# Optimization experiments

Measured on AMD Instinct MI355X. Metric: run time of the kernel, lower is better.

## Reference

```python
import math
import jax
import jax.numpy as jnp
from jax import lax

D_MODEL = 1024
BATCH = 4
SEQ = 4096
DEPTH = 4
DEC_BATCH = 2
DEC_SEQ = 16384

N_EVEN = (DEPTH + 1) // 2
N_ODD = DEPTH // 2
MIX_WIDTH = D_MODEL
S5_WIDTH = D_MODEL // 2
S5_GROUP = 16
S5_GROUPS = S5_WIDTH // S5_GROUP
S5_STATE = 64
RW_WIDTH = D_MODEL // 2
RW_HEAD = 64
RW_HEADS = RW_WIDTH // RW_HEAD
RW_LORA = 32
RW_DECAY_SCALE = math.exp(-0.5)
RW_GN_EPS = 64e-5
EVEN_IN = 2 * S5_WIDTH + 4 * RW_WIDTH + 2 * RW_LORA
EVEN_SPLITS = (S5_WIDTH, 2 * S5_WIDTH, 2 * S5_WIDTH + RW_WIDTH, 2 * S5_WIDTH + 2 * RW_WIDTH, 2 * S5_WIDTH + 3 * RW_WIDTH, 2 * S5_WIDTH + 4 * RW_WIDTH, 2 * S5_WIDTH + 4 * RW_WIDTH + RW_LORA)
HY_WIDTH = D_MODEL
HY_ORDER = 2
HY_BANDS = 16
HY_EMB = 1 + 2 * HY_BANDS
HY_HIDDEN = 64
HY_FAST_DECAY = 0.3
HY_SLOW_DECAY = 1.5
HY_DECAY_TARGET = 1e-2
LN_EPS = 1e-5
DN_ALPHA = (2 * DEPTH) ** 0.25
DN_BETA = (8 * DEPTH) ** -0.25


def layer_norm(x, g, b):
    xf = x.astype(jnp.float32)
    mean = jnp.mean(xf, -1, keepdims=True)
    var = jnp.mean(jnp.square(xf - mean), -1, keepdims=True)
    y = (xf - mean) * lax.rsqrt(var + LN_EPS) * g.astype(jnp.float32) + b.astype(jnp.float32)
    return y.astype(x.dtype)


def token_shift(x, mu):
    xp = jnp.pad(x, ((0, 0), (1, 1), (0, 0)))
    return x + mu * (0.5 * (xp[:, :-2] + xp[:, 2:]) - x)


def short_conv3(x, w, b):
    xp = jnp.pad(x, ((0, 0), (1, 1), (0, 0)))
    return xp[:, :-2] * w[0] + xp[:, 1:-1] * w[1] + xp[:, 2:] * w[2] + b


def diagonal_linear_scan(lam_bar, drive):
    decay = jnp.broadcast_to(lam_bar, (drive.shape[0], 1) + lam_bar.shape)

    def combine(left, right):
        a_l, b_l = left
        a_r, b_r = right
        return a_l * a_r, a_r * b_l + b_r

    _, states = lax.associative_scan(combine, (decay, drive), axis=0)
    return states


def s5_branch(u, p, i):
    f32 = jnp.float32
    bsz, L, _ = u.shape
    uf = u.astype(f32)
    b_mat = lax.complex(p["s5_b_re"][i].astype(f32), p["s5_b_im"][i].astype(f32))
    ug = uf.reshape(bsz, L, S5_GROUPS, S5_GROUP).astype(jnp.complex64)
    bu = jnp.einsum("blgp,gnp->lbgn", ug, b_mat)
    y = uf * p["s5_d"][i].astype(f32)
    for d in range(2):
        lam = lax.complex(p["s5_lambda_re"][i][d].astype(f32), p["s5_lambda_im"][i][d].astype(f32))
        dt = jnp.exp(p["s5_log_step"][i][d].astype(f32))[:, None]
        lam_bar = jnp.exp(lam * dt)
        drive = bu * ((lam_bar - 1.0) / lam)
        if d == 1:
            drive = jnp.flip(drive, 0)
        states = diagonal_linear_scan(lam_bar, drive)
        if d == 1:
            states = jnp.flip(states, 0)
        c_mat = lax.complex(p["s5_c_re"][i][d].astype(f32), p["s5_c_im"][i][d].astype(f32))
        y = y + jnp.einsum("lbgn,gpn->blgp", states, c_mat).real.reshape(bsz, L, S5_WIDTH)
    y = jax.nn.gelu(y)
    return y * jax.nn.sigmoid(y @ p["s5_glu_w"][i].astype(f32) + p["s5_glu_b"][i].astype(f32))


def rwkv7_scan(r, w, k, v, kk, b):
    bsz, L, H, N = r.shape

    def step(S, inp):
        r_t, w_t, k_t, v_t, kk_t, b_t = inp
        sa = jnp.einsum("bhvk,bhk->bhv", S, -kk_t)
        S = S * w_t[:, :, None, :] + sa[..., None] * b_t[:, :, None, :] + v_t[..., None] * k_t[:, :, None, :]
        y = jnp.einsum("bhvk,bhk->bhv", S, r_t)
        return S, y

    S0 = jnp.zeros((bsz, H, N, N), jnp.float32)
    xs = (jnp.moveaxis(r, 1, 0), jnp.moveaxis(w, 1, 0), jnp.moveaxis(k, 1, 0),
          jnp.moveaxis(v, 1, 0), jnp.moveaxis(kk, 1, 0), jnp.moveaxis(b, 1, 0))
    _, ys = lax.scan(step, S0, xs)
    return jnp.moveaxis(ys, 0, 1)


def rwkv7_branch(r, k, v, wd, ad, p, i):
    f32 = jnp.float32
    bsz, L, _ = r.shape
    hs = (bsz, L, RW_HEADS, RW_HEAD)
    mu = p["rw_mu_rkv"][i].astype(f32)
    mu_l = p["rw_mu_lora"][i].astype(f32)
    r = token_shift(r.astype(f32), mu[0])
    k = token_shift(k.astype(f32), mu[1])
    v = token_shift(v.astype(f32), mu[2])
    wt = jnp.tanh(token_shift(wd.astype(f32), mu_l[0]))
    at = token_shift(ad.astype(f32), mu_l[1])
    kk = (k * p["rw_k_k"][i].astype(f32)).reshape(hs)
    kk = kk / jnp.maximum(jnp.sqrt(jnp.sum(kk * kk, -1, keepdims=True)), 1e-12)
    rh = r.reshape(hs)
    vh = v.reshape(hs)
    k_a = p["rw_k_a"][i].astype(f32)
    outs = []
    for d in range(2):
        decay = jnp.exp(-RW_DECAY_SCALE * jax.nn.sigmoid(p["rw_w0"][i][d].astype(f32) + wt @ p["rw_w_up"][i][d].astype(f32)))
        a = jax.nn.sigmoid(p["rw_a0"][i][d].astype(f32) + at @ p["rw_a_up"][i].astype(f32))
        k_d = (k * (1.0 + (a - 1.0) * k_a)).reshape(hs)
        b_d = kk * a.reshape(hs)
        seq = (rh, decay.reshape(hs), k_d, vh, kk, b_d)
        if d == 1:
            seq = tuple(jnp.flip(t, 1) for t in seq)
        y_d = rwkv7_scan(*seq)
        outs.append(jnp.flip(y_d, 1) if d == 1 else y_d)
    y = outs[0] + outs[1]
    mean = jnp.mean(y, -1, keepdims=True)
    var = jnp.mean(jnp.square(y - mean), -1, keepdims=True)
    y = ((y - mean) * lax.rsqrt(var + RW_GN_EPS)).reshape(bsz, L, RW_WIDTH)
    y = y * p["rw_lnx_w"][i].astype(f32) + p["rw_lnx_b"][i].astype(f32)
    bonus = jnp.sum(rh * k.reshape(hs) * p["rw_r_k"][i].astype(f32), -1, keepdims=True) * vh
    return y + bonus.reshape(bsz, L, RW_WIDTH)


def even_mixer(x, p, i):
    f32 = jnp.float32
    proj = x @ p["ev_w_in"][i]
    u_a, z_a, r, k, v, z_b, wd, ad = jnp.split(proj, EVEN_SPLITS, axis=-1)
    y_a = s5_branch(u_a, p, i) * jax.nn.silu(z_a.astype(f32))
    y_b = rwkv7_branch(r, k, v, wd, ad, p, i) * jax.nn.silu(z_b.astype(f32))
    y = jnp.concatenate([y_a, y_b], axis=-1).astype(x.dtype)
    return y @ p["ev_w_out"][i]


def hyena_filters(L, p, i):
    f32 = jnp.float32
    t = jnp.linspace(0.0, 1.0, L, dtype=f32)[:, None]
    w = 2.0 * math.pi * jnp.arange(L, dtype=f32)[:, None] / L
    f = jnp.linspace(1e-4, HY_BANDS - 1, HY_BANDS, dtype=f32)[None, :]
    z = jnp.concatenate([t, jnp.cos(f * w), -jnp.sin(f * w)], axis=-1)
    freq = p["hy_f_freq"][i].astype(f32)
    h = jnp.sin(freq * (z @ p["hy_f_w1"][i].astype(f32) + p["hy_f_b1"][i].astype(f32)))
    h = jnp.sin(freq * (h @ p["hy_f_w2"][i].astype(f32) + p["hy_f_b2"][i].astype(f32)))
    h = (h @ p["hy_f_w3"][i].astype(f32)).reshape(L, 2, HY_ORDER, HY_WIDTH)
    deltas = jnp.abs(jnp.linspace(math.log(HY_DECAY_TARGET) / HY_SLOW_DECAY, math.log(HY_DECAY_TARGET) / HY_FAST_DECAY, HY_WIDTH, dtype=f32))
    h = h * jnp.exp(-t * deltas)[:, None, None, :]
    h = h * lax.rsqrt(jnp.sum(h * h, axis=(0, 1), keepdims=True))
    g = jnp.concatenate([h[:, 0], jnp.zeros((1, HY_ORDER, HY_WIDTH), f32), jnp.flip(h[1:, 1], 0)], axis=0)
    return jnp.fft.rfft(g, axis=0)


def hyena_mixer(x, p, i):
    f32 = jnp.float32
    bsz, L, _ = x.shape
    proj = x @ p["hy_w_in"][i]
    streams = short_conv3(proj[..., :3 * HY_WIDTH].astype(f32), p["hy_short_w"][i].astype(f32), p["hy_short_b"][i].astype(f32))
    v, x1, x2 = jnp.split(streams, 3, axis=-1)
    gate = proj[..., 3 * HY_WIDTH:].astype(f32)
    g_hat = hyena_filters(L, p, i)
    f_bias = p["hy_f_bias"][i].astype(f32)
    z = v
    for o, x_o in enumerate((x1, x2)):
        zc = jnp.fft.irfft(jnp.fft.rfft(z, n=2 * L, axis=1) * g_hat[:, o], n=2 * L, axis=1)[:, :L]
        z = x_o * (zc + z * f_bias[o])
    y = (z * jax.nn.silu(gate)).astype(x.dtype)
    return y @ p["hy_w_out"][i]


def encoder_trunk(x, p):
    for layer in range(DEPTH):
        i = layer // 2
        if layer % 2 == 0:
            f = even_mixer(x, p, i)
        else:
            f = hyena_mixer(x, p, i)
        x = layer_norm(DN_ALPHA * x + f, p["ln_g"][layer], p["ln_b"][layer])
    return x


def setup_inputs(seed: int = 0) -> dict:
    key = jax.random.key(seed)
    ks = iter(jax.random.split(key, 40))
    f32 = jnp.float32

    def nrm(shape, scale):
        return scale * jax.random.normal(next(ks), shape, f32)

    def unif(shape, lo, hi):
        return jax.random.uniform(next(ks), shape, f32, minval=lo, maxval=hi)

    NE, NO, G, N, P = N_EVEN, N_ODD, S5_GROUPS, S5_STATE, S5_GROUP
    return {
        "x_prompt": nrm((BATCH, SEQ, D_MODEL), 1.0),
        "x_sample": nrm((DEC_BATCH, DEC_SEQ, D_MODEL), 1.0),
        "ev_w_in": nrm((NE, D_MODEL, EVEN_IN), D_MODEL ** -0.5),
        "ev_w_out": nrm((NE, MIX_WIDTH, D_MODEL), DN_BETA * MIX_WIDTH ** -0.5),
        "s5_lambda_re": -0.5 * (1.0 + nrm((NE, 2, G, N), 0.02)),
        "s5_lambda_im": math.pi * jnp.arange(N, dtype=f32) + nrm((NE, 2, G, N), 0.01),
        "s5_log_step": unif((NE, 2, G), math.log(1e-3), math.log(1e-1)),
        "s5_b_re": nrm((NE, G, N, P), (2 * P) ** -0.5),
        "s5_b_im": nrm((NE, G, N, P), (2 * P) ** -0.5),
        "s5_c_re": nrm((NE, 2, G, P, N), (2 * N) ** -0.5),
        "s5_c_im": nrm((NE, 2, G, P, N), (2 * N) ** -0.5),
        "s5_d": nrm((NE, S5_WIDTH), 1.0),
        "s5_glu_w": nrm((NE, S5_WIDTH, S5_WIDTH), S5_WIDTH ** -0.5),
        "s5_glu_b": nrm((NE, S5_WIDTH), 0.01),
        "rw_mu_rkv": unif((NE, 3, RW_WIDTH), 0.0, 1.0),
        "rw_mu_lora": unif((NE, 2, RW_LORA), 0.0, 1.0),
        "rw_w0": jnp.linspace(-4.0, 2.0, RW_WIDTH, dtype=f32) + nrm((NE, 2, RW_WIDTH), 0.1),
        "rw_w_up": nrm((NE, 2, RW_LORA, RW_WIDTH), 0.1 * RW_LORA ** -0.5),
        "rw_a0": nrm((NE, 2, RW_WIDTH), 0.1),
        "rw_a_up": nrm((NE, RW_LORA, RW_WIDTH), 0.1 * RW_LORA ** -0.5),
        "rw_k_k": 0.85 + nrm((NE, RW_WIDTH), 0.02),
        "rw_k_a": 1.0 + nrm((NE, RW_WIDTH), 0.02),
# ... rest of the reference not shown
```

## Files before the change

### kernel.hip

```cpp
#include <hip/hip_runtime.h>
#include <hip/hip_cooperative_groups.h>
#include <cstdio>
#include <cstdint>
namespace cg = cooperative_groups;

#ifndef ONE_LAUNCH
#define ONE_LAUNCH 1
#endif

#define DEVI __device__ __forceinline__
constexpr int NT = 512;
constexpr int T = 49152;
constexpr int TPROMPT = 16384;
constexpr int LDS_BYTES = 133120;
constexpr int NPH_EVEN = 11, NPH_ODD = 6;
constexpr int NPHASES = 2 * (NPH_EVEN + NPH_ODD);

typedef __attribute__((ext_vector_type(8))) short bf16x8;
typedef __attribute__((ext_vector_type(4))) float f32x4;
typedef unsigned short ushort_t;
typedef float f32x2 __attribute__((ext_vector_type(2)));

struct Params { const float* in[38]; float* out; unsigned char* ws; int ph_lo; int ph_hi; };

// ... 16 lines not shown
constexpr size_t OFF_Z1 = OFF_GS + 256 * 2 * GS_PER;
constexpr size_t OFF_XB_ODD = 4 * SZ1;
constexpr size_t OFF_H2 = OFF_XB_ODD + SZ1;

DEVI int tidx() { int t = threadIdx.x; asm volatile("" : "+v"(t)); return t; }
DEVI int bidx() { int b = blockIdx.x; asm volatile("" : "+r"(b)); return __builtin_amdgcn_readfirstlane(b); }
DEVI ushort_t f2bf(float f) { unsigned u = __float_as_uint(f); u += 0x7fffu + ((u >> 16) & 1u); return (ushort_t)(u >> 16); }
DEVI float bf2f(ushort_t h) { return __uint_as_float(((unsigned)h) << 16); }
DEVI unsigned pack2(float a, float b) { return (unsigned)f2bf(a) | ((unsigned)f2bf(b) << 16); }
DEVI float wsum(float v) {
#pragma unroll
  for (int m = 32; m >= 1; m >>= 1) v += __shfl_xor(v, m);
  return v;
}
DEVI void wave_sync() { __builtin_amdgcn_fence(__ATOMIC_RELEASE, "wavefront"); __builtin_amdgcn_wave_barrier(); __builtin_amdgcn_fence(__ATOMIC_ACQUIRE, "wavefront"); }
DEVI void seq_of(int tok, int& s0, int& L) {
  if (tok < TPROMPT) { s0 = tok & ~4095; L = 4096; } else { s0 = TPROMPT + ((tok - TPROMPT) & ~16383); L = 16384; }
}
struct XSrc { const float* xp; const float* xs; const float* xo; };
DEVI XSrc xsrc(const Params& p) {
  XSrc x; x.xp = p.in[I_XP]; x.xs = p.in[I_XS]; x.xo = p.out;
  asm volatile("" : "+r"(x.xp), "+r"(x.xs), "+r"(x.xo));
  return x;
}
DEVI const float* xrow(const XSrc& x, int layer, int tok) {
  if (layer == 0) return tok < TPROMPT ? x.xp + (size_t)tok * 1024 : x.xs + (size_t)(tok - TPROMPT) * 1024;
  return x.xo + (size_t)tok * 1024;
}
DEVI float sigmoidf_(float x) { return 1.f / (1.f + expf(-x)); }
DEVI float fast_sigmoid(float x) { return __builtin_amdgcn_rcpf(1.f + __builtin_amdgcn_exp2f(-1.4426950408889634f * x)); }
// ... 248 lines not shown
  pg8::gemm_phase<Epi>((PG8_LAS unsigned char*)lds, g, S, E);
  __syncthreads();
}

__device__ void xb_convert(const Params& p, ushort_t* XB) {
  const size_t n4 = (size_t)T * 1024 / 4, np4 = (size_t)TPROMPT * 1024 / 4;
  const float4* xp = (const float4*)p.in[I_XP]; const float4* xs = (const float4*)p.in[I_XS];
  for (size_t e = (size_t)bidx() * NT + tidx(); e < n4; e += (size_t)gridDim.x * NT) {
    const float4 v = e < np4 ? xp[e] : xs[e - np4];
    ((uint2*)XB)[e] = uint2{pack2(v.x, v.y), pack2(v.z, v.w)};
  }
}
__device__ void zero_fill(ushort_t* dst, size_t n) {
  for (size_t e = (size_t)bidx() * NT + tidx(); e < n / 8; e += (size_t)gridDim.x * NT) ((uint4*)dst)[e] = uint4{0, 0, 0, 0};
}
__device__ void hy_transpose(const ushort_t* __restrict__ PH3, ushort_t* __restrict__ Y, unsigned char* lds) {
  ushort_t* tile = (ushort_t*)lds;
  const int tid = tidx(), r = tid >> 3, c8 = (tid & 7) * 8;
  for (int t = bidx(); t < (T / 64) * 16; t += gridDim.x) {
    const int tok0 = (t >> 4) * 64, c0 = (t & 15) * 64;
    int s0, L; seq_of(tok0, s0, L);
    const uint4 v = *(const uint4*)(PH3 + (size_t)s0 * 1024 + (size_t)(c0 + r) * L + (tok0 - s0) + c8);
    __syncthreads();
    *(uint4*)(tile + r * 72 + c8) = v;
    __syncthreads();
    unsigned o[4];
#pragma unroll
    for (int e = 0; e < 4; ++e) o[e] = (unsigned)tile[(c8 + 2 * e) * 72 + r] | ((unsigned)tile[(c8 + 2 * e + 1) * 72 + r] << 16);
    *(uint4*)(Y + (size_t)(tok0 + r) * 1024 + c0 + c8) = uint4{o[0], o[1], o[2], o[3]};
  }
}

__device__ void ln_phase(const Params& p, int layer, const ushort_t* __restrict__ F, ushort_t* __restrict__ XB, bool dry = false) {
  const int lane = tidx() & 63, gw = bidx() * (NT / 64) + (tidx() >> 6), nw = gridDim.x * (NT / 64);
  const float alpha = 1.681792830507429f;
  const float4* g4 = (const float4*)(p.in[I_LNG] + layer * 1024);
  const float4* b4 = (const float4*)(p.in[I_LNB] + layer * 1024);
  const XSrc xs_ = xsrc(p);
  for (int row0 = gw; row0 < T / 2; row0 += nw) {
    float4 v[2][4];
#pragma unroll
    for (int h = 0; h < 2; ++h) {
      const int row = row0 + h * (T / 2);
      const float4* x4 = (const float4*)xrow(xs_, layer, row);
      const uint2* f2 = (const uint2*)(F + (size_t)row * 1024);
#pragma unroll
      for (int e = 0; e < 4; ++e) {
        const float4 a = x4[lane + 64 * e];
        const uint2 fw = f2[lane + 64 * e];
        const float4 f = float4{__uint_as_float(fw.x << 16), __uint_as_float(fw.x & 0xffff0000u), __uint_as_float(fw.y << 16), __uint_as_float(fw.y & 0xffff0000u)};
        v[h][e] = float4{alpha * a.x + f.x, alpha * a.y + f.y, alpha * a.z + f.z, alpha * a.w + f.w};
      }
    }
#pragma unroll
    for (int h = 0; h < 2; ++h) {
      const int row = row0 + h * (T / 2);
      float s = 0.f;
#pragma unroll
      for (int e = 0; e < 4; ++e) s += v[h][e].x + v[h][e].y + v[h][e].z + v[h][e].w;
      const float mean = wsum(s) * (1.f / 1024.f);
      float q = 0.f;
#pragma unroll
      for (int e = 0; e < 4; ++e) {
        v[h][e].x -= mean; v[h][e].y -= mean; v[h][e].z -= mean; v[h][e].w -= mean;
        q += v[h][e].x * v[h][e].x + v[h][e].y * v[h][e].y + v[h][e].z * v[h][e].z + v[h][e].w * v[h][e].w;
      }
      const float rs = rsqrtf(wsum(q) * (1.f / 1024.f) + 1e-5f);
      float4* o4 = (float4*)(p.out + (size_t)row * 1024);
#pragma unroll
      for (int e = 0; e < 4; ++e) {
        const float4 g = g4[lane + 64 * e], b = b4[lane + 64 * e];
        const float4 o = float4{v[h][e].x * rs * g.x + b.x, v[h][e].y * rs * g.y + b.y, v[h][e].z * rs * g.z + b.z, v[h][e].w * rs * g.w + b.w};
        if (!dry) o4[lane + 64 * e] = o;
        if (XB) ((uint2*)(XB + (size_t)row * 1024))[lane + 64 * e] = uint2{pack2(o.x, o.y), pack2(o.z, o.w)};
      }
    }
  }
}

struct cplx { float x, y; };
DEVI cplx cmul(cplx a, cplx b) { return cplx{a.x * b.x - a.y * b.y, a.x * b.y + a.y * b.x}; }
DEVI void s5_consts(const Params& p, int i, int d, int g, int n, cplx& lb, cplx& coef) {
  const int idx = ((i * 2 + d) * 32 + g) * 64 + n;
  const float lre = p.in[I_LRE][idx], lim = p.in[I_LIM][idx];
  const float dt = expf(p.in[I_LSTEP][(i * 2 + d) * 32 + g]);
  const float mag = expf(lre * dt);
  float sn, cs; sincosf(lim * dt, &sn, &cs);
  lb = cplx{mag * cs, mag * sn};
  const float nr = lb.x - 1.f, ni = lb.y, den = 1.f / (lre * lre + lim * lim);
  coef = cplx{(nr * lre + ni * lim) * den, (ni * lre - nr * lim) * den};
}
// ... 126 lines not shown
          wave_sync();
          f32x4 acc{0.f, 0.f, 0.f, 0.f};
#pragma unroll
          for (int kk = 0; kk < 4; ++kk) {
            bf16x8 a = *(const bf16x8*)(X + (lane & 15) * 136 + kk * 32 + (lane >> 4) * 8);
            acc = __builtin_amdgcn_mfma_f32_16x16x32_bf16(a, cf[kk], acc, 0, 0, 0);
          }
          wave_sync();
#pragma unroll
          for (int r = 0; r < 4; ++r) {
            const int tl = tb * 16 + (lane >> 4) * 4 + r;
            const size_t o = (size_t)(q * 256 + sb * 64 + tl) * 512 + g * 16 + pcol;
            if (d == 0) YS[o] = acc[r] + dd * U[tl * 16 + pcol];
            else {
              const float yv = ysp[r] + acc[r];
              YG[(size_t)(q * 256 + sb * 64 + tl) * 1024 + 512 + g * 16 + pcol] = f2bf(gelu_tanh(yv));
            }
          }
        }
      }
    }
  }
}

struct RwConst { float mur, muk, muv, mul, w0, a0, kk, ka; };
struct RwRow { float r, k, v, l; };
DEVI RwRow rw_load_row(const ushort_t* PRW, int tok, int s0, int L, int h, int lane) {
  RwRow o{0.f, 0.f, 0.f, 0.f};
  if (tok >= s0 && tok < s0 + L) {
    const ushort_t* row = PRW + (size_t)tok * 2112;
    const int cc = h * 64 + lane;
// ... 28 lines not shown

template <int NS>
DEVI void rw_prologue_blk(const RwRow* R, int lane, const RwConst& c, const bf16x8* BF, int dir, ushort_t* LTm,
                          float* Wd, float* KKd, float* BBd, float* KDd, float* RRd, float* VVd) {
#pragma unroll
  for (int e = 0; e < NS; ++e) {
    const RwRow& rm = R[e]; const RwRow& rc = R[e + 1]; const RwRow& rn = R[e + 2];
    const float rr = rc.r + c.mur * (0.5f * (rm.r + rn.r) - rc.r);
    const float kx = rc.k + c.muk * (0.5f * (rm.k + rn.k) - rc.k);
    const float vv = rc.v + c.muv * (0.5f * (rm.v + rn.v) - rc.v);
    float ll = rc.l + c.mul * (0.5f * (rm.l + rn.l) - rc.l);
    ll = lane < 32 ? fast_tanh(ll) : ll;
    RRd[e * 64 + lane] = rr; VVd[e * 64 + lane] = vv; KDd[e * 64 + lane] = kx;
    LTm[e * 72 + lane] = f2bf(ll);
  }
  wave_sync();
  {
    const int row = lane & (NS - 1), kq8 = (lane >> 4) * 8;
    const bf16x8 aw = *(const bf16x8*)(LTm + row * 72 + kq8);
    const bf16x8 aa = *(const bf16x8*)(LTm + row * 72 + 32 + kq8);
#pragma unroll
    for (int nt = 0; nt < 4; ++nt) {
      const f32x4 z = {0.f, 0.f, 0.f, 0.f};
      const f32x4 dw = __builtin_amdgcn_mfma_f32_16x16x32_bf16(aw, BF[(dir * 4 + nt) * 64 + lane], z, 0, 0, 0);
      const f32x4 da = __builtin_amdgcn_mfma_f32_16x16x32_bf16(aa, BF[(8 + nt) * 64 + lane], z, 0, 0, 0);
      if ((lane >> 4) < NS / 4) {
#pragma unroll
        for (int r = 0; r < 4; ++r) {
          const int o = ((lane >> 4) * 4 + r) * 64 + nt * 16 + (lane & 15);
          Wd[o] = dw[r]; BBd[o] = da[r];
        }
      }
    }
  }
  wave_sync();
#pragma unroll
  for (int e = 0; e < NS; ++e) {
    const float accw = c.w0 + Wd[e * 64 + lane], acca = c.a0 + BBd[e * 64 + lane], kx = KDd[e * 64 + lane];
    const float dec = __builtin_amdgcn_exp2f(-0.8750387749145276f * fast_sigmoid(accw));
    const float a = fast_sigmoid(acca);
    const float kkr = kx * c.kk;
    const float ss = wsum_fast(kkr * kkr);
    const float kkn = kkr * __builtin_amdgcn_rsqf(fmaxf(ss, 1e-24f));
    Wd[e * 64 + lane] = dec; KKd[e * 64 + lane] = kkn; BBd[e * 64 + lane] = kkn * a; KDd[e * 64 + lane] = kx * (1.f + (a - 1.f) * c.ka);
  }
}
DEVI void rw_fill_bf(const Params& p, int i, int h, bf16x8* BF, int tid, int nthr = NT) {
  for (int e = tid; e < 768; e += nthr) {
    const int which = e >> 8, nt = (e >> 6) & 3, l = e & 63;
    const int n = nt * 16 + (l & 15), k0 = (l >> 4) * 8;
// ... 43 lines not shown
    c.mur = p.in[I_MURKV][(i * 3 + 0) * 512 + cc]; c.muk = p.in[I_MURKV][(i * 3 + 1) * 512 + cc]; c.muv = p.in[I_MURKV][(i * 3 + 2) * 512 + cc];
    c.mul = p.in[I_MULORA][i * 64 + lane];
    c.w0 = p.in[I_W0][(i * 2 + dir) * 512 + cc]; c.a0 = p.in[I_A0][(i * 2 + dir) * 512 + cc];
    c.kk = p.in[I_KK][i * 512 + cc]; c.ka = p.in[I_KA][i * 512 + cc];
    const size_t it = ((size_t)(q * 8 + h) * 2 + dir);
    int sq0, sqL; seq_of(q * 256, sq0, sqL);
    float* Op = CH + it * 8192 + (role ? 0 : 4096);
    f32x2 S2[8][4];
    int diag = (role && vq == kq) ? 1 : 0;
    asm volatile("" : "+v"(diag));
#pragma unroll
    for (int r = 0; r < 8; ++r)
#pragma unroll
      for (int jj = 0; jj < 4; ++jj) S2[r][jj] = f32x2{(diag && (2 * jj == r)) ? 1.f : 0.f, (diag && (2 * jj + 1 == r)) ? 1.f : 0.f};
    const float vsel = role ? 0.f : 1.f;
    for (int blk = 0; blk < 32; ++blk) {
      {
        RwRow R[6];
#pragma unroll
        for (int j = 0; j < 6; ++j) {
          const int st = blk * 8 + role * 4 + j - 1;
          R[j] = rw_load_row(PRW, dir ? (q * 256 + 255 - st) : (q * 256 + st), sq0, sqL, h, lane);
        }
        {
          const int s = role * 4;
          rw_prologue_blk<4>(R, lane, c, BF, dir, LTm, Wd + s * 64, KKd + s * 64, BBd + s * 64, KDd + s * 64, RRd + s * 64, VVd + s * 64);
        }
      }
      __syncthreads();
#pragma unroll 2
      for (int s = 0; s < 8; ++s) {
        f32x2 kk2[4], w2[4], b2[4], kd2[4], vv2[4];
        RW_LOAD8(kk2, KKd + s * 64 + 8 * kq);
        RW_LOAD8(vv2, VVd + s * 64 + 8 * vq);
        RW_LOAD8(w2, Wd + s * 64 + 8 * kq);
        RW_LOAD8(b2, BBd + s * 64 + 8 * kq);
        RW_LOAD8(kd2, KDd + s * 64 + 8 * kq);
        float sa[8];
#pragma unroll
        for (int r = 0; r < 8; ++r) {
          f32x2 a = S2[r][0] * kk2[0];
          a = S2[r][1] * kk2[1] + a; a = S2[r][2] * kk2[2] + a; a = S2[r][3] * kk2[3] + a;
          sa[r] = -red8(a.x + a.y);
        }
#pragma unroll
        for (int r = 0; r < 8; ++r) {
          const float vr = ((r & 1) ? vv2[r >> 1].y : vv2[r >> 1].x) * vsel;
          const f32x2 sa2 = f32x2{sa[r], sa[r]}, v2 = f32x2{vr, vr};
#pragma unroll
          for (int jj = 0; jj < 4; ++jj) S2[r][jj] = S2[r][jj] * w2[jj] + sa2 * b2[jj] + v2 * kd2[jj];
        }
      }
      __syncthreads();
    }
#pragma unroll
    for (int r = 0; r < 8; ++r) {
      float* dst = Op + (8 * vq + r) * 64 + 8 * kq;
      *(float4*)dst = float4{S2[r][0].x, S2[r][0].y, S2[r][1].x, S2[r][1].y};
      *(float4*)(dst + 4) = float4{S2[r][2].x, S2[r][2].y, S2[r][3].x, S2[r][3].y};
    }
  }
}

__device__ void rwkv_scan3(const Params& p, int i, unsigned char* lds, bool dry = false) {
  const ushort_t* PRW = (const ushort_t*)(p.ws + OFF_PRW);
  float* CH = (float*)(p.ws + OFF_PS5);
  float* YR = (float*)(p.ws + OFF_YS);
  const int tid = tidx(), lane = tid & 63, wave = tid >> 6;
// ... 18 lines not shown
    const int cc = h * 64 + lane;
    c.mur = p.in[I_MURKV][(i * 3 + 0) * 512 + cc]; c.muk = p.in[I_MURKV][(i * 3 + 1) * 512 + cc]; c.muv = p.in[I_MURKV][(i * 3 + 2) * 512 + cc];
    c.mul = p.in[I_MULORA][i * 64 + lane];
    c.w0 = p.in[I_W0][(i * 2 + dir) * 512 + cc]; c.a0 = p.in[I_A0][(i * 2 + dir) * 512 + cc];
    c.kk = p.in[I_KK][i * 512 + cc]; c.ka = p.in[I_KA][i * 512 + cc];
    const size_t it = ((size_t)(q * 8 + h) * 2 + dir);
    int sq0, sqL; seq_of(q * 256, sq0, sqL);
    const float* Qp = CH + it * 8192 + 4096;
    f32x2 S2[8][4];
#pragma unroll
    for (int r = 0; r < 8; ++r) {
      const float* src = Qp + (8 * vq + r) * 64 + 8 * kq;
      const float4 a = *(const float4*)src, b = *(const float4*)(src + 4);
      S2[r][0] = f32x2{a.x, a.y}; S2[r][1] = f32x2{a.z, a.w}; S2[r][2] = f32x2{b.x, b.y}; S2[r][3] = f32x2{b.z, b.w};
    }
    for (int blk = 0; blk < 32; ++blk) {
      {
        RwRow R[10];
#pragma unroll
        for (int j = 0; j < 10; ++j) {
          const int st = blk * 8 + j - 1;
          R[j] = rw_load_row(PRW, dir ? (q * 256 + 255 - st) : (q * 256 + st), sq0, sqL, h, lane);
        }
        rw_prologue_blk<8>(R, lane, c, BF, dir, LTm, Wd, KKd, BBd, KDd, RRd, VVd);
      }
      wave_sync();
#pragma unroll 2
      for (int s = 0; s < 8; ++s) {
        f32x2 kk2[4], w2[4], b2[4], kd2[4], vv2[4], r2[4];
        RW_LOAD8(kk2, KKd + s * 64 + 8 * kq);
        RW_LOAD8(vv2, VVd + s * 64 + 8 * vq);
        RW_LOAD8(w2, Wd + s * 64 + 8 * kq);
        RW_LOAD8(b2, BBd + s * 64 + 8 * kq);
        RW_LOAD8(kd2, KDd + s * 64 + 8 * kq);
        RW_LOAD8(r2, RRd + s * 64 + 8 * kq);
        float sa[8];
#pragma unroll
        for (int r = 0; r < 8; ++r) {
          f32x2 a = S2[r][0] * kk2[0];
          a = S2[r][1] * kk2[1] + a; a = S2[r][2] * kk2[2] + a; a = S2[r][3] * kk2[3] + a;
          sa[r] = -red8(a.x + a.y);
// ... 4 lines not shown
          const float vr = (r & 1) ? vv2[r >> 1].y : vv2[r >> 1].x;
          const f32x2 sa2 = f32x2{sa[r], sa[r]}, v2 = f32x2{vr, vr};
          f32x2 ya = f32x2{0.f, 0.f};
#pragma unroll
          for (int jj = 0; jj < 4; ++jj) {
            S2[r][jj] = S2[r][jj] * w2[jj] + sa2 * b2[jj] + v2 * kd2[jj];
            ya = S2[r][jj] * r2[jj] + ya;
          }
          const float yr = red8(ya.x + ya.y);
          ysel = (kq == r) ? yr : ysel;
        }
        const int st = blk * 8 + s;
        const int tok = dir ? (q * 256 + 255 - st) : (q * 256 + st);
        if (!dry) atomicAdd(YR + (size_t)tok * 512 + h * 64 + lane, ysel);
      }
      wave_sync();
    }
  }
}

__device__ void rwkv_carry(const Params& p, unsigned char* lds, bool dry = false) {
  float* CH = (float*)(p.ws + OFF_PS5);
  float* Ps = (float*)lds;
  float* Ss = Ps + 4096;
  const int tid = tidx(), v = tid >> 4, ks = (tid & 15) * 4;
  for (int bi = bidx(); bi < 192; bi += gridDim.x) {
    const int half = bi & 1, dir = (bi >> 1) & 1, h = (bi >> 2) & 7, s = bi >> 5;
    int cs, n;
    if (s < 4) { cs = s * 16; n = 16; } else { cs = 64 + (s - 4) * 64; n = 64; }
    float4 cur{0.f, 0.f, 0.f, 0.f};
    float4 pq0, pq1, qv;
// ... 21 lines not shown
        qv = *(const float4*)(Pn + 4096 + (half * 32 + v) * 64 + ks);
      }
      __syncthreads();
#pragma unroll 8
      for (int j = 0; j < 64; ++j) {
        const float sv = Ss[v * 64 + j];
        const float4 pr = *(const float4*)(Ps + j * 64 + ks);
        acc.x += sv * pr.x; acc.y += sv * pr.y; acc.z += sv * pr.z; acc.w += sv * pr.w;
      }
      cur = acc;
    }
    __syncthreads();
  }
}

__device__ void rwkv_post(const Params& p, int i) {
  const ushort_t* __restrict__ PRW = (const ushort_t*)(p.ws + OFF_PRW);
  const float* __restrict__ YR = (const float*)(p.ws + OFF_YS);
  ushort_t* __restrict__ Y = (ushort_t*)(p.ws + OFF_Y);
  const int lane = tidx() & 63, gw = bidx() * 8 + (tidx() >> 6), nw = gridDim.x * 8;
  for (int item = gw; item < (T / 4) * 8; item += nw) {
    const int tok0 = (item >> 3) * 4, h = item & 7, cc = h * 64 + lane;
    int s0, L; seq_of(tok0, s0, L);
    float r[6], k[6], v[6], g[4], y[4];
#pragma unroll
    for (int j = 0; j < 6; ++j) {
      const int tok = tok0 - 1 + j;
      r[j] = 0.f; k[j] = 0.f; v[j] = 0.f;
      if (tok >= s0 && tok < s0 + L) {
        const ushort_t* row = PRW + (size_t)tok * 2112;
        r[j] = bf2f(row[cc]); k[j] = bf2f(row[512 + cc]); v[j] = bf2f(row[1024 + cc]);
      }
    }
#pragma unroll
    for (int e = 0; e < 4; ++e) { g[e] = bf2f(PRW[(size_t)(tok0 + e) * 2112 + 1536 + cc]); y[e] = YR[(size_t)(tok0 + e) * 512 + cc]; }
    const float mur = p.in[I_MURKV][(i * 3 + 0) * 512 + cc], muk = p.in[I_MURKV][(i * 3 + 1) * 512 + cc], muv = p.in[I_MURKV][(i * 3 + 2) * 512 + cc];
    const float lw = p.in[I_LNXW][i * 512 + cc], lb = p.in[I_LNXB][i * 512 + cc], rk = p.in[I_RK][i * 512 + cc];
#pragma unroll
    for (int e = 0; e < 4; ++e) {
      const float rr = r[e + 1] + mur * (0.5f * (r[e] + r[e + 2]) - r[e + 1]);
      const float kx = k[e + 1] + muk * (0.5f * (k[e] + k[e + 2]) - k[e + 1]);
      const float vv = v[e + 1] + muv * (0.5f * (v[e] + v[e + 2]) - v[e + 1]);
      const float mean = wsum_fast(y[e]) * (1.f / 64.f);
      const float dlt = y[e] - mean;
      const float var = wsum_fast(dlt * dlt) * (1.f / 64.f);
      const float yn = dlt * __builtin_amdgcn_rsqf(var + 64e-5f) * lw + lb;
      const float bonus = wsum_fast(rr * kx * rk) * vv;
      Y[(size_t)(tok0 + e) * 1024 + 512 + cc] = f2bf((yn + bonus) * (g[e] * fast_sigmoid(g[e])));
    }
  }
}

__device__ void hy_filter_mlp(const Params& p, int i) {
  float* H2 = (float*)(p.ws + OFF_H2);
  const int lane = tidx() & 63, gw = bidx() * 8 + (tidx() >> 6), nw = gridDim.x * 8;
  const float fr = p.in[I_FFREQ][i * 64 + lane], b1 = p.in[I_FB1][i * 64 + lane], b2 = p.in[I_FB2][i * 64 + lane];
  for (int row = gw; row < 20480; row += nw) {
    const int L = row < 4096 ? 4096 : 16384, t = row < 4096 ? row : row - 4096;
    const float w = 6.283185307179586f * (float)t / (float)L;
    float z = 0.f;
    if (lane == 0) z = (float)t / (float)(L - 1);
    else if (lane <= 32) {
      const int bi = (lane - 1) & 15;
      const float f = 1e-4f + (float)bi * ((15.f - 1e-4f) / 15.f);
// ... 11 lines not shown
}

DEVI constexpr int swz(int i) { return i ^ ((i & 32) ? 21 : 0) ^ ((i & 64) ? 26 : 0); }
DEVI int swzF(int t) { return (swz(t >> 1) << 1) | (t & 1); }
DEVI f32x2 cmul_pk(f32x2 a, float c, float sn) { return a * f32x2{c, c} + f32x2{-a.y, a.x} * f32x2{sn, sn}; }
template <int LOGN, int NSEQ>
__device__ void fft_dif(float2* buf_) {
  constexpr int N = 1 << LOGN;
  f32x2* buf = (f32x2*)buf_;
  const int tid = tidx();
#pragma unroll
  for (int ps = 0; ps < LOGN / 2; ++ps) {
    const int lh = LOGN - 1 - 2 * ps;
    const int h = 1 << lh, hh = h >> 1;
    const float inv2h = 1.f / (float)(2 * h);
#pragma unroll 2
    for (int qg = tid; qg < NSEQ * N / 4; qg += NT) {
      const int q = qg & (N / 4 - 1), sb = (qg >> (LOGN - 2)) << LOGN;
      const int pos = q & (hh - 1), grp = q >> (lh - 1);
      const int e0 = sb + swz((grp << (lh + 1)) + pos);
      const int o1 = swz(hh), o2 = swz(h), o3 = swz(h + hh);
      const f32x2 x0 = buf[e0], x1 = buf[e0 ^ o1], x2 = buf[e0 ^ o2], x3 = buf[e0 ^ o3];
      const float f1 = (float)pos * inv2h;
      const float c1 = __builtin_amdgcn_cosf(f1), s1 = -__builtin_amdgcn_sinf(f1);
      const float c2 = c1 * c1 - s1 * s1, s2 = 2.f * c1 * s1;
      const f32x2 a0 = x0 + x2, a1 = x1 + x3;
      const f32x2 a2 = cmul_pk(x0 - x2, c1, s1);
      const f32x2 t3 = cmul_pk(x1 - x3, c1, s1);
      const f32x2 a3 = f32x2{t3.y, -t3.x};
      buf[e0] = a0 + a1;
      buf[e0 ^ o1] = cmul_pk(a0 - a1, c2, s2);
// ... 1 lines not shown
      buf[e0 ^ o3] = cmul_pk(a2 - a3, c2, s2);
    }
    __syncthreads();
  }
}
template <int LOGN, int NSEQ>
__device__ void fft_dit_inv(float2* buf_) {
  constexpr int N = 1 << LOGN;
  f32x2* buf = (f32x2*)buf_;
  const int tid = tidx();
#pragma unroll
  for (int ps = 0; ps < LOGN / 2; ++ps) {
    const int lh = 2 * ps;
    const int h = 1 << lh;
    const float inv4h = 1.f / (float)(4 * h);
#pragma unroll 2
    for (int qg = tid; qg < NSEQ * N / 4; qg += NT) {
      const int q = qg & (N / 4 - 1), sb = (qg >> (LOGN - 2)) << LOGN;
      const int pos = q & (h - 1), grp = q >> lh;
      const int e0 = sb + swz((grp << (lh + 2)) + pos);
      const int o1 = swz(h), o2 = swz(2 * h), o3 = swz(3 * h);
      const f32x2 x0 = buf[e0], x1 = buf[e0 ^ o1], x2 = buf[e0 ^ o2], x3 = buf[e0 ^ o3];
      const float f2 = (float)pos * inv4h;
      const float c2 = __builtin_amdgcn_cosf(f2), s2 = __builtin_amdgcn_sinf(f2);
      const float c1 = c2 * c2 - s2 * s2, s1 = 2.f * c2 * s2;
      const f32x2 b1 = cmul_pk(x1, c1, s1), b3 = cmul_pk(x3, c1, s1);
      const f32x2 a0 = x0 + b1, a1 = x0 - b1, a2 = x2 + b3, a3 = x2 - b3;
      const f32x2 cc2 = cmul_pk(a2, c2, s2);
      const f32x2 t3 = cmul_pk(a3, c2, s2);
      const f32x2 cc3 = f32x2{-t3.y, t3.x};
      buf[e0] = a0 + cc2;
      buf[e0 ^ o2] = a0 - cc2;
      buf[e0 ^ o1] = a1 + cc3;
      buf[e0 ^ o3] = a1 - cc3;
    }
    __syncthreads();
  }
}
template <int LOGN, int NSEQ>
__device__ void spectrum_extract(const float2* buf, float4* __restrict__ GPa, float4* __restrict__ GPb, float scale_a, float scale_b) {
  constexpr int Lc = 1 << LOGN;
  for (int jg = tidx(); jg < NSEQ * Lc / 2; jg += NT) {
    const int j = jg & (Lc / 2 - 1), sq = jg >> (LOGN - 1), sb = sq << LOGN;
    float4* GP = sq ? GPb : GPa;
    const float scale = sq ? scale_b : scale_a;
    if (j == 0) {
      const float2 c = buf[sb], ch = buf[sb + 1];
      GP[0] = float4{(c.x + c.y) * scale, (c.x - c.y) * scale, ch.x * scale, -ch.y * scale};
    } else {
      const int pos = 2 * j;
      const int k = (int)(__brev((unsigned)pos) >> (32 - LOGN));
      const int p2 = pos ^ ((1 << (31 - __clz(pos))) - 1);
      const int sp1 = sb + swz(pos), sp2 = sb + swz(p2);
      float2 C1 = buf[sp1], C2 = buf[sp2];
      float2 E{0.5f * (C1.x + C2.x), 0.5f * (C1.y - C2.y)}, D{0.5f * (C1.x - C2.x), 0.5f * (C1.y + C2.y)};
      float2 O{D.y, -D.x};
      const float f = (float)k * (1.f / (float)(2 * Lc));
      const float wc = __builtin_amdgcn_cosf(f), wsn = -__builtin_amdgcn_sinf(f);
      float2 wO{wc * O.x - wsn * O.y, wc * O.y + wsn * O.x};
      GP[j] = float4{(E.x + wO.x) * scale, (E.y + wO.y) * scale, (E.x - wO.x) * scale, -(E.y - wO.y) * scale};
    }
  }
}
template <int LOGN, int NSEQ>
__device__ void spectrum_mul(float2* buf, const float4* __restrict__ GP) {
  constexpr int Lc = 1 << LOGN;
  for (int jg = tidx(); jg < NSEQ * Lc / 2; jg += NT) {
    const int j = jg & (Lc / 2 - 1), sb = (jg >> (LOGN - 1)) << LOGN;
    const float4 gp = GP[j];
    if (j == 0) {
      const float2 c = buf[sb], ch = buf[sb + 1];
      const float Y0 = (c.x + c.y) * gp.x, YL = (c.x - c.y) * gp.y;
      buf[sb] = float2{0.5f * (Y0 + YL), 0.5f * (Y0 - YL)};
      buf[sb + 1] = float2{ch.x * gp.z + ch.y * gp.w, ch.y * gp.z - ch.x * gp.w};
    } else {
      const int pos = 2 * j;
      const int k = (int)(__brev((unsigned)pos) >> (32 - LOGN));
      const int p2 = pos ^ ((1 << (31 - __clz(pos))) - 1);
      const int sp1 = sb + swz(pos), sp2 = sb + swz(p2);
      float2 C1 = buf[sp1], C2 = buf[sp2];
      float2 E{0.5f * (C1.x + C2.x), 0.5f * (C1.y - C2.y)}, D{0.5f * (C1.x - C2.x), 0.5f * (C1.y + C2.y)};
// ... 406 lines not shown
```

Measured before the change: 11.95 ms.

## Software-prefetch next iteration loads across LN, transpose, RWKV phases and relax syncs

Adds register double-buffering so the next row or tile is loaded before the current one is processed, in the layer norm, Hyena transpose, RWKV post-processing and RWKV recurrence prologue loops. Replaces full memory fences and __syncthreads with lighter LDS-only barriers, and swaps tanh-GELU for a sigmoid form. It also raises unroll factors in the FFT and spectrum loops. The extra prefetch buffers raise register pressure, which could cut occupancy, and the lighter barriers depend on only LDS ordering being needed.

```diff
diff --git a/kernel.hip b/kernel.hip
--- a/kernel.hip
+++ b/kernel.hip
@@ -54,6 +54,8 @@
   return v;
 }
 DEVI void wave_sync() { __builtin_amdgcn_fence(__ATOMIC_RELEASE, "wavefront"); __builtin_amdgcn_wave_barrier(); __builtin_amdgcn_fence(__ATOMIC_ACQUIRE, "wavefront"); }
+DEVI void wave_sync_lds() { asm volatile("" ::: "memory"); __builtin_amdgcn_wave_barrier(); asm volatile("" ::: "memory"); }
+DEVI void block_sync_lds() { asm volatile("s_waitcnt lgkmcnt(0)" ::: "memory"); __builtin_amdgcn_s_barrier(); asm volatile("" ::: "memory"); }
 DEVI void seq_of(int tok, int& s0, int& L) {
   if (tok < TPROMPT) { s0 = tok & ~4095; L = 4096; } else { s0 = TPROMPT + ((tok - TPROMPT) & ~16383); L = 16384; }
 }
@@ -332,16 +334,23 @@
 __device__ void zero_fill(ushort_t* dst, size_t n) {
   for (size_t e = (size_t)bidx() * NT + tidx(); e < n / 8; e += (size_t)gridDim.x * NT) ((uint4*)dst)[e] = uint4{0, 0, 0, 0};
 }
+DEVI uint4 hy_tr_load(const ushort_t* __restrict__ PH3, int t, int r, int c8) {
+  const int tok0 = (t >> 4) * 64, c0 = (t & 15) * 64;
+  int s0, L; seq_of(tok0, s0, L);
+  return *(const uint4*)(PH3 + (size_t)s0 * 1024 + (size_t)(c0 + r) * L + (tok0 - s0) + c8);
+}
 __device__ void hy_transpose(const ushort_t* __restrict__ PH3, ushort_t* __restrict__ Y, unsigned char* lds) {
   ushort_t* tile = (ushort_t*)lds;
   const int tid = tidx(), r = tid >> 3, c8 = (tid & 7) * 8;
-  for (int t = bidx(); t < (T / 64) * 16; t += gridDim.x) {
+  const int nt = (T / 64) * 16, t_first = bidx();
+  uint4 v = uint4{0, 0, 0, 0};
+  if (t_first < nt) v = hy_tr_load(PH3, t_first, r, c8);
+  for (int t = t_first; t < nt; t += gridDim.x) {
     const int tok0 = (t >> 4) * 64, c0 = (t & 15) * 64;
-    int s0, L; seq_of(tok0, s0, L);
-    const uint4 v = *(const uint4*)(PH3 + (size_t)s0 * 1024 + (size_t)(c0 + r) * L + (tok0 - s0) + c8);
-    __syncthreads();
+    block_sync_lds();
     *(uint4*)(tile + r * 72 + c8) = v;
-    __syncthreads();
+    if (t + (int)gridDim.x < nt) v = hy_tr_load(PH3, t + gridDim.x, r, c8);
+    block_sync_lds();
     unsigned o[4];
 #pragma unroll
     for (int e = 0; e < 4; ++e) o[e] = (unsigned)tile[(c8 + 2 * e) * 72 + r] | ((unsigned)tile[(c8 + 2 * e + 1) * 72 + r] << 16);
@@ -349,50 +358,58 @@
   }
 }
 
+struct LnIn { float4 x[2][4]; uint2 f[2][4]; };
+DEVI void ln_load(const XSrc& xs_, int layer, const ushort_t* __restrict__ F, int row0, int lane, LnIn& o) {
+#pragma unroll
+  for (int h = 0; h < 2; ++h) {
+    const int row = row0 + h * (T / 2);
+    const float4* x4 = (const float4*)xrow(xs_, layer, row);
+    const uint2* f2 = (const uint2*)(F + (size_t)row * 1024);
+#pragma unroll
+    for (int e = 0; e < 4; ++e) { o.x[h][e] = x4[lane + 64 * e]; o.f[h][e] = f2[lane + 64 * e]; }
+  }
+}
 __device__ void ln_phase(const Params& p, int layer, const ushort_t* __restrict__ F, ushort_t* __restrict__ XB, bool dry = false) {
   const int lane = tidx() & 63, gw = bidx() * (NT / 64) + (tidx() >> 6), nw = gridDim.x * (NT / 64);
   const float alpha = 1.681792830507429f;
   const float4* g4 = (const float4*)(p.in[I_LNG] + layer * 1024);
   const float4* b4 = (const float4*)(p.in[I_LNB] + layer * 1024);
   const XSrc xs_ = xsrc(p);
+  LnIn cur, nxt;
+  if (gw < T / 2) ln_load(xs_, layer, F, gw, lane, cur);
   for (int row0 = gw; row0 < T / 2; row0 += nw) {
-    float4 v[2][4];
+    if (row0 + nw < T / 2) ln_load(xs_, layer, F, row0 + nw, lane, nxt);
 #pragma unroll
     for (int h = 0; h < 2; ++h) {
       const int row = row0 + h * (T / 2);
-      const float4* x4 = (const float4*)xrow(xs_, layer, row);
-      const uint2* f2 = (const uint2*)(F + (size_t)row * 1024);
+      float4 v[4];
+      float s = 0.f;
 #pragma unroll
       for (int e = 0; e < 4; ++e) {
-        const float4 a = x4[lane + 64 * e];
-        const uint2 fw = f2[lane + 64 * e];
-        const float4 f = float4{__uint_as_float(fw.x << 16), __uint_as_float(fw.x & 0xffff0000u), __uint_as_float(fw.y << 16), __uint_as_float(fw.y & 0xffff0000u)};
-        v[h][e] = float4{alpha * a.x + f.x, alpha * a.y + f.y, alpha * a.z + f.z, alpha * a.w + f.w};
-      }
-    }
-#pragma unroll
-    for (int h = 0; h < 2; ++h) {
-      const int row = row0 + h * (T / 2);
-      float s = 0.f;
-#pragma unroll
-      for (int e = 0; e < 4; ++e) s += v[h][e].x + v[h][e].y + v[h][e].z + v[h][e].w;
+        const float4 a = cur.x[h][e];
+        const uint2 fw = cur.f[h][e];
+        v[e] = float4{alpha * a.x + __uint_as_float(fw.x << 16), alpha * a.y + __uint_as_float(fw.x & 0xffff0000u),
+                      alpha * a.z + __uint_as_float(fw.y << 16), alpha * a.w + __uint_as_float(fw.y & 0xffff0000u)};
+        s += v[e].x + v[e].y + v[e].z + v[e].w;
+      }
       const float mean = wsum(s) * (1.f / 1024.f);
       float q = 0.f;
 #pragma unroll
       for (int e = 0; e < 4; ++e) {
-        v[h][e].x -= mean; v[h][e].y -= mean; v[h][e].z -= mean; v[h][e].w -= mean;
-        q += v[h][e].x * v[h][e].x + v[h][e].y * v[h][e].y + v[h][e].z * v[h][e].z + v[h][e].w * v[h][e].w;
+        v[e].x -= mean; v[e].y -= mean; v[e].z -= mean; v[e].w -= mean;
+        q += v[e].x * v[e].x + v[e].y * v[e].y + v[e].z * v[e].z + v[e].w * v[e].w;
       }
       const float rs = rsqrtf(wsum(q) * (1.f / 1024.f) + 1e-5f);
       float4* o4 = (float4*)(p.out + (size_t)row * 1024);
 #pragma unroll
       for (int e = 0; e < 4; ++e) {
         const float4 g = g4[lane + 64 * e], b = b4[lane + 64 * e];
-        const float4 o = float4{v[h][e].x * rs * g.x + b.x, v[h][e].y * rs * g.y + b.y, v[h][e].z * rs * g.z + b.z, v[h][e].w * rs * g.w + b.w};
+        const float4 o = float4{v[e].x * rs * g.x + b.x, v[e].y * rs * g.y + b.y, v[e].z * rs * g.z + b.z, v[e].w * rs * g.w + b.w};
         if (!dry) o4[lane + 64 * e] = o;
         if (XB) ((uint2*)(XB + (size_t)row * 1024))[lane + 64 * e] = uint2{pack2(o.x, o.y), pack2(o.z, o.w)};
       }
     }
+    cur = nxt;
   }
 }
 
@@ -549,7 +566,7 @@
             if (d == 0) YS[o] = acc[r] + dd * U[tl * 16 + pcol];
             else {
               const float yv = ysp[r] + acc[r];
-              YG[(size_t)(q * 256 + sb * 64 + tl) * 1024 + 512 + g * 16 + pcol] = f2bf(gelu_tanh(yv));
+              YG[(size_t)(q * 256 + sb * 64 + tl) * 1024 + 512 + g * 16 + pcol] = f2bf(yv * fast_sigmoid(1.5957691216f * (yv + 0.044715f * yv * yv * yv)));
             }
           }
         }
@@ -608,7 +625,7 @@
     RRd[e * 64 + lane] = rr; VVd[e * 64 + lane] = vv; KDd[e * 64 + lane] = kx;
     LTm[e * 72 + lane] = f2bf(ll);
   }
-  wave_sync();
+  wave_sync_lds();
   {
     const int row = lane & (NS - 1), kq8 = (lane >> 4) * 8;
     const bf16x8 aw = *(const bf16x8*)(LTm + row * 72 + kq8);
@@ -627,7 +644,7 @@
       }
     }
   }
-  wave_sync();
+  wave_sync_lds();
 #pragma unroll
   for (int e = 0; e < NS; ++e) {
     const float accw = c.w0 + Wd[e * 64 + lane], acca = c.a0 + BBd[e * 64 + lane], kx = KDd[e * 64 + lane];
@@ -701,20 +718,25 @@
 #pragma unroll
       for (int jj = 0; jj < 4; ++jj) S2[r][jj] = f32x2{(diag && (2 * jj == r)) ? 1.f : 0.f, (diag && (2 * jj + 1 == r)) ? 1.f : 0.f};
     const float vsel = role ? 0.f : 1.f;
+    RwRow R[6];
+#pragma unroll
+    for (int j = 0; j < 6; ++j) {
+      const int st = role * 4 + j - 1;
+      R[j] = rw_load_row(PRW, dir ? (q * 256 + 255 - st) : (q * 256 + st), sq0, sqL, h, lane);
+    }
     for (int blk = 0; blk < 32; ++blk) {
       {
-        RwRow R[6];
+        const int s = role * 4;
+        rw_prologue_blk<4>(R, lane, c, BF, dir, LTm, Wd + s * 64, KKd + s * 64, BBd + s * 64, KDd + s * 64, RRd + s * 64, VVd + s * 64);
+      }
+      if (blk + 1 < 32) {
 #pragma unroll
         for (int j = 0; j < 6; ++j) {
-          const int st = blk * 8 + role * 4 + j - 1;
+          const int st = (blk + 1) * 8 + role * 4 + j - 1;
           R[j] = rw_load_row(PRW, dir ? (q * 256 + 255 - st) : (q * 256 + st), sq0, sqL, h, lane);
         }
-        {
-          const int s = role * 4;
-          rw_prologue_blk<4>(R, lane, c, BF, dir, LTm, Wd + s * 64, KKd + s * 64, BBd + s * 64, KDd + s * 64, RRd + s * 64, VVd + s * 64);
-        }
-      }
-      __syncthreads();
+      }
+      block_sync_lds();
 #pragma unroll 2
       for (int s = 0; s < 8; ++s) {
         f32x2 kk2[4], w2[4], b2[4], kd2[4], vv2[4];
@@ -738,7 +760,7 @@
           for (int jj = 0; jj < 4; ++jj) S2[r][jj] = S2[r][jj] * w2[jj] + sa2 * b2[jj] + v2 * kd2[jj];
         }
       }
-      __syncthreads();
+      block_sync_lds();
     }
 #pragma unroll
     for (int r = 0; r < 8; ++r) {
@@ -787,17 +809,22 @@
       const float4 a = *(const float4*)src, b = *(const float4*)(src + 4);
       S2[r][0] = f32x2{a.x, a.y}; S2[r][1] = f32x2{a.z, a.w}; S2[r][2] = f32x2{b.x, b.y}; S2[r][3] = f32x2{b.z, b.w};
     }
+    RwRow R[10];
+#pragma unroll
+    for (int j = 0; j < 10; ++j) {
+      const int st = j - 1;
+      R[j] = rw_load_row(PRW, dir ? (q * 256 + 255 - st) : (q * 256 + st), sq0, sqL, h, lane);
+    }
     for (int blk = 0; blk < 32; ++blk) {
-      {
-        RwRow R[10];
+      rw_prologue_blk<8>(R, lane, c, BF, dir, LTm, Wd, KKd, BBd, KDd, RRd, VVd);
+      if (blk + 1 < 32) {
 #pragma unroll
         for (int j = 0; j < 10; ++j) {
-          const int st = blk * 8 + j - 1;
+          const int st = (blk + 1) * 8 + j - 1;
           R[j] = rw_load_row(PRW, dir ? (q * 256 + 255 - st) : (q * 256 + st), sq0, sqL, h, lane);
         }
-        rw_prologue_blk<8>(R, lane, c, BF, dir, LTm, Wd, KKd, BBd, KDd, RRd, VVd);
-      }
-      wave_sync();
+      }
+      wave_sync_lds();
 #pragma unroll 2
       for (int s = 0; s < 8; ++s) {
         f32x2 kk2[4], w2[4], b2[4], kd2[4], vv2[4], r2[4];
@@ -832,7 +859,7 @@
         const int tok = dir ? (q * 256 + 255 - st) : (q * 256 + st);
         if (!dry) atomicAdd(YR + (size_t)tok * 512 + h * 64 + lane, ysel);
       }
-      wave_sync();
+      wave_sync_lds();
     }
   }
 }
@@ -884,40 +911,47 @@
   }
 }
 
+struct PostIn { float r[6], k[6], v[6], g[4], y[4]; };
+DEVI void post_load(const ushort_t* __restrict__ PRW, const float* __restrict__ YR, int item, int lane, PostIn& o) {
+  const int tok0 = (item >> 3) * 4, h = item & 7, cc = h * 64 + lane;
+  int s0, L; seq_of(tok0, s0, L);
+#pragma unroll
+  for (int j = 0; j < 6; ++j) {
+    const int tok = tok0 - 1 + j;
+    o.r[j] = 0.f; o.k[j] = 0.f; o.v[j] = 0.f;
+    if (tok >= s0 && tok < s0 + L) {
+      const ushort_t* row = PRW + (size_t)tok * 2112;
+      o.r[j] = bf2f(row[cc]); o.k[j] = bf2f(row[512 + cc]); o.v[j] = bf2f(row[1024 + cc]);
+    }
+  }
+#pragma unroll
+  for (int e = 0; e < 4; ++e) { o.g[e] = bf2f(PRW[(size_t)(tok0 + e) * 2112 + 1536 + cc]); o.y[e] = YR[(size_t)(tok0 + e) * 512 + cc]; }
+}
 __device__ void rwkv_post(const Params& p, int i) {
   const ushort_t* __restrict__ PRW = (const ushort_t*)(p.ws + OFF_PRW);
   const float* __restrict__ YR = (const float*)(p.ws + OFF_YS);
   ushort_t* __restrict__ Y = (ushort_t*)(p.ws + OFF_Y);
   const int lane = tidx() & 63, gw = bidx() * 8 + (tidx() >> 6), nw = gridDim.x * 8;
+  PostIn cur, nxt;
+  if (gw < (T / 4) * 8) post_load(PRW, YR, gw, lane, cur);
   for (int item = gw; item < (T / 4) * 8; item += nw) {
     const int tok0 = (item >> 3) * 4, h = item & 7, cc = h * 64 + lane;
-    int s0, L; seq_of(tok0, s0, L);
-    float r[6], k[6], v[6], g[4], y[4];
-#pragma unroll
-    for (int j = 0; j < 6; ++j) {
-      const int tok = tok0 - 1 + j;
-      r[j] = 0.f; k[j] = 0.f; v[j] = 0.f;
-      if (tok >= s0 && tok < s0 + L) {
-        const ushort_t* row = PRW + (size_t)tok * 2112;
-        r[j] = bf2f(row[cc]); k[j] = bf2f(row[512 + cc]); v[j] = bf2f(row[1024 + cc]);
-      }
-    }
-#pragma unroll
-    for (int e = 0; e < 4; ++e) { g[e] = bf2f(PRW[(size_t)(tok0 + e) * 2112 + 1536 + cc]); y[e] = YR[(size_t)(tok0 + e) * 512 + cc]; }
+    if (item + nw < (T / 4) * 8) post_load(PRW, YR, item + nw, lane, nxt);
     const float mur = p.in[I_MURKV][(i * 3 + 0) * 512 + cc], muk = p.in[I_MURKV][(i * 3 + 1) * 512 + cc], muv = p.in[I_MURKV][(i * 3 + 2) * 512 + cc];
     const float lw = p.in[I_LNXW][i * 512 + cc], lb = p.in[I_LNXB][i * 512 + cc], rk = p.in[I_RK][i * 512 + cc];
 #pragma unroll
     for (int e = 0; e < 4; ++e) {
-      const float rr = r[e + 1] + mur * (0.5f * (r[e] + r[e + 2]) - r[e + 1]);
-      const float kx = k[e + 1] + muk * (0.5f * (k[e] + k[e + 2]) - k[e + 1]);
-      const float vv = v[e + 1] + muv * (0.5f * (v[e] + v[e + 2]) - v[e + 1]);
-      const float mean = wsum_fast(y[e]) * (1.f / 64.f);
-      const float dlt = y[e] - mean;
+      const float rr = cur.r[e + 1] + mur * (0.5f * (cur.r[e] + cur.r[e + 2]) - cur.r[e + 1]);
+      const float kx = cur.k[e + 1] + muk * (0.5f * (cur.k[e] + cur.k[e + 2]) - cur.k[e + 1]);
+      const float vv = cur.v[e + 1] + muv * (0.5f * (cur.v[e] + cur.v[e + 2]) - cur.v[e + 1]);
+      const float mean = wsum_fast(cur.y[e]) * (1.f / 64.f);
+      const float dlt = cur.y[e] - mean;
       const float var = wsum_fast(dlt * dlt) * (1.f / 64.f);
       const float yn = dlt * __builtin_amdgcn_rsqf(var + 64e-5f) * lw + lb;
       const float bonus = wsum_fast(rr * kx * rk) * vv;
-      Y[(size_t)(tok0 + e) * 1024 + 512 + cc] = f2bf((yn + bonus) * (g[e] * fast_sigmoid(g[e])));
-    }
+      Y[(size_t)(tok0 + e) * 1024 + 512 + cc] = f2bf((yn + bonus) * (cur.g[e] * fast_sigmoid(cur.g[e])));
+    }
+    cur = nxt;
   }
 }
 
@@ -959,7 +993,7 @@
     const int lh = LOGN - 1 - 2 * ps;
     const int h = 1 << lh, hh = h >> 1;
     const float inv2h = 1.f / (float)(2 * h);
-#pragma unroll 2
+#pragma unroll 4
     for (int qg = tid; qg < NSEQ * N / 4; qg += NT) {
       const int q = qg & (N / 4 - 1), sb = (qg >> (LOGN - 2)) << LOGN;
       const int pos = q & (hh - 1), grp = q >> (lh - 1);
@@ -991,7 +1025,7 @@
     const int lh = 2 * ps;
     const int h = 1 << lh;
     const float inv4h = 1.f / (float)(4 * h);
-#pragma unroll 2
+#pragma unroll 4
     for (int qg = tid; qg < NSEQ * N / 4; qg += NT) {
       const int q = qg & (N / 4 - 1), sb = (qg >> (LOGN - 2)) << LOGN;
       const int pos = q & (h - 1), grp = q >> lh;
@@ -1017,6 +1051,7 @@
 template <int LOGN, int NSEQ>
 __device__ void spectrum_extract(const float2* buf, float4* __restrict__ GPa, float4* __restrict__ GPb, float scale_a, float scale_b) {
   constexpr int Lc = 1 << LOGN;
+#pragma unroll 2
   for (int jg = tidx(); jg < NSEQ * Lc / 2; jg += NT) {
     const int j = jg & (Lc / 2 - 1), sq = jg >> (LOGN - 1), sb = sq << LOGN;
     float4* GP = sq ? GPb : GPa;
@@ -1042,6 +1077,7 @@
 template <int LOGN, int NSEQ>
 __device__ void spectrum_mul(float2* buf, const float4* __restrict__ GP) {
   constexpr int Lc = 1 << LOGN;
+#pragma unroll 2
   for (int jg = tidx(); jg < NSEQ * Lc / 2; jg += NT) {
     const int j = jg & (Lc / 2 - 1), sb = (jg >> (LOGN - 1)) << LOGN;
     const float4 gp = GP[j];
```

Measured after the change: 11.72 ms. No clear change (-2.0%).
